# Kernel tuning notes

Measured on AMD Instinct MI355X. Metric: run time of the kernel, lower is better.

## Reference

```python
"""One inference step of a hybrid flow-matching backbone (Hymba-style parallel head groups).

Each trunk layer: sandwich-RMSNorm + adaLN modulated token mixing, where one combined input
projection feeds two parallel head groups (bidirectional chunkwise mLSTM, 8 heads x 128, and a
multi-scale centred-pooling mixer, 4 channel groups x 256 with windows 2/4/8/16), whose outputs
are concatenated into one output projection; then a sandwich-normalised adaLN-modulated
squared-ReLU MLP (hidden 4*D_MODEL).

Group (i), context pass: context tokens read only context tokens, modulated by c_ctx, scans
start from zero state. Group (ii), denoising step: latent tokens (flattened GRID_W-wide grid),
modulated by c; each mLSTM direction's latent scan starts from the cached final context state of
that direction; pooling windows stay inside a grid row and never see context tokens.

Inputs:
  x_prompt (BATCH, SEQ, D_MODEL), x_sample (DEC_BATCH, DEC_SEQ, D_MODEL), c (DEC_BATCH, D_MODEL)
  state_C (DEC_BATCH, DEPTH, 2, N_HEADS, HEAD_DIM, HEAD_DIM)  stabilised mLSTM matrix memory [fwd, bwd]
  state_n (DEC_BATCH, DEPTH, 2, N_HEADS, HEAD_DIM)            stabilised normaliser vector
  state_m (DEC_BATCH, DEPTH, 2, N_HEADS)                      log-scale stabiliser
  c_ctx (D_MODEL,) and per-layer weights (leading DEPTH axis).
Returns (y_prompt, y_sample, new_state_C, new_state_n, new_state_m):
  y_prompt (BATCH, SEQ, D_MODEL), y_sample (DEC_BATCH, DEC_SEQ, D_MODEL),
  new_state_C (BATCH, DEPTH, 2, N_HEADS, HEAD_DIM, HEAD_DIM), new_state_n (BATCH, DEPTH, 2, N_HEADS, HEAD_DIM),
  new_state_m (BATCH, DEPTH, 2, N_HEADS)  -- final context-scan states of each direction.
Memory convention: h = q^T C / max(|q.n|, exp(-m)) with C stored as (key_dim, value_dim).
"""
import jax, jax.numpy as jnp
from jax import lax

D_MODEL = 2048
BATCH = 16
SEQ = 256
DEPTH = 1
DEC_BATCH = 8
DEC_SEQ = 2048

GRID_W = 64
MLSTM_WIDTH = D_MODEL // 2
N_HEADS = 8
HEAD_DIM = MLSTM_WIDTH // N_HEADS
POOL_WIDTH = D_MODEL - MLSTM_WIDTH
POOL_WINDOWS = (2, 4, 8, 16)
N_POOL_GROUPS = len(POOL_WINDOWS)
POOL_GROUP_DIM = POOL_WIDTH // N_POOL_GROUPS
N_GATES = 4
PROJ_WIDTH = 4 * MLSTM_WIDTH + N_GATES * N_HEADS + POOL_WIDTH
D_FF = 4 * D_MODEL
CHUNK = 128
N_MOD = 6
EPS = 1e-6


def _rmsnorm(x, w):
    xf = x.astype(jnp.float32)
    xf = xf * lax.rsqrt(jnp.mean(xf * xf, axis=-1, keepdims=True) + EPS)
    return (xf * w.astype(jnp.float32)).astype(x.dtype)


def _adaln(cond, ada_w, ada_b):
    mod = jax.nn.silu(cond) @ ada_w + ada_b
    return mod.reshape(cond.shape[0], N_MOD, D_MODEL)


def _mlstm_scan(q, k, v, li, lf, C0, n0, m0):
    """Chunkwise-parallel stabilised mLSTM, one direction.
    q,k,v (B,T,H,Dh) f32; li (log input gate), lf (log forget gate) (B,T,H);
    C0 (B,H,Dh,Dh), n0 (B,H,Dh), m0 (B,H). Returns h (B,T,H,Dh) and final (C, n, m)."""
    B, T, H, Dh = q.shape
    nc = T // CHUNK

    def to_chunks(a):
        a = a.reshape((B, nc, CHUNK, H) + a.shape[3:])
        return jnp.moveaxis(a, (1, 3), (0, 2))

    mask = jnp.tril(jnp.ones((CHUNK, CHUNK), dtype=bool))

    def step(carry, xs):
        C, n, m = carry
        qc, kc, vc, lic, lfc = xs
        b = jnp.cumsum(lfc, axis=-1)
        dmat = jnp.where(mask, b[..., :, None] - b[..., None, :] + lic[..., None, :], -jnp.inf)
        m_inter = b + m[..., None]
        m_t = jnp.maximum(m_inter, jnp.max(dmat, axis=-1))
        s = jnp.einsum('bhtd,bhsd->bhts', qc, kc) * jnp.exp(dmat - m_t[..., None])
        g = jnp.exp(m_inter - m_t)
        num = g[..., None] * jnp.einsum('bhtd,bhde->bhte', qc, C) + jnp.einsum('bhts,bhse->bhte', s, vc)
        den = g * jnp.einsum('bhtd,bhd->bht', qc, n) + jnp.sum(s, axis=-1)
        h = num / jnp.maximum(jnp.abs(den), jnp.exp(-m_t))[..., None]
        b_last = b[..., -1]
        decay = b_last[..., None] - b + lic
        m_new = jnp.maximum(b_last + m, jnp.max(decay, axis=-1))
        wk = kc * jnp.exp(decay - m_new[..., None])[..., None]
        g_state = jnp.exp(b_last + m - m_new)
        C_new = g_state[..., None, None] * C + jnp.einsum('bhsd,bhse->bhde', wk, vc)
        n_new = g_state[..., None] * n + jnp.sum(wk, axis=2)
        return (C_new, n_new, m_new), h

    (C, n, m), h = lax.scan(step, (C0, n0, m0),
                            (to_chunks(q), to_chunks(k), to_chunks(v), to_chunks(li), to_chunks(lf)))
    h = jnp.moveaxis(h, (0, 2), (1, 3)).reshape(B, T, H, Dh)
    return h, C, n, m


def _mlstm_bidir(q, k, v, gates, C0, n0, m0):
    li_f = gates[:, :, 0]
    lf_f = jax.nn.log_sigmoid(gates[:, :, 1])
    li_b = gates[:, :, 2]
    lf_b = jax.nn.log_sigmoid(gates[:, :, 3])
    rev = lambda a: jnp.flip(a, axis=1)
    h_f, Cf, nf, mf = _mlstm_scan(q, k, v, li_f, lf_f, C0[:, 0], n0[:, 0], m0[:, 0])
    h_b, Cb, nb, mb = _mlstm_scan(rev(q), rev(k), rev(v), rev(li_b), rev(lf_b), C0[:, 1], n0[:, 1], m0[:, 1])
    h = h_f + rev(h_b)
    return h, jnp.stack([Cf, Cb], axis=1), jnp.stack([nf, nb], axis=1), jnp.stack([mf, mb], axis=1)


def _centred_pool_minus_self(x, window):
    L = x.shape[-2]
    xf = x.astype(jnp.float32)
    cs = jnp.cumsum(xf, axis=-2)
    cs = jnp.concatenate([jnp.zeros_like(cs[..., :1, :]), cs], axis=-2)
    t = jnp.arange(L)
    lo = jnp.maximum(t - window // 2, 0)
    hi = jnp.minimum(t + window // 2, L)
    total = jnp.take(cs, hi, axis=-2) - jnp.take(cs, lo, axis=-2)
    mean = total / (hi - lo).astype(jnp.float32)[:, None]
    return (mean - xf).astype(x.dtype)


def _pool_mixer(u, pool_w, pool_scale, grid_w):
    B, L, _ = u.shape
    if grid_w is not None:
        rows = L // grid_w
        u = u.reshape(B, rows, grid_w, POOL_WIDTH)
    groups = [_centred_pool_minus_self(u[..., gi * POOL_GROUP_DIM:(gi + 1) * POOL_GROUP_DIM], w)
              for gi, w in enumerate(POOL_WINDOWS)]
    p = jnp.stack(groups, axis=-2)
    y = jnp.einsum('...gc,gcd->...gd', p, pool_w).reshape(B, L, POOL_WIDTH)
    return y * pool_scale


def _layer(x, mod, C0, n0, m0, w_in, gate_bias, mlstm_norm_w, pool_w, pool_scale, w_out, norm_w, w1, w2, grid_w):
    B, T, _ = x.shape
    shift_a, scale_a, gate_a, shift_f, scale_f, gate_f = [mod[:, i][:, None, :] for i in range(N_MOD)]
    h = _rmsnorm(x, norm_w[0]) * (1 + scale_a) + shift_a
    proj = h @ w_in
    M = MLSTM_WIDTH
    q, k, v, o, g, u = jnp.split(proj, [M, 2 * M, 3 * M, 4 * M, 4 * M + N_GATES * N_HEADS], axis=-1)
    f32 = jnp.float32
    q = q.reshape(B, T, N_HEADS, HEAD_DIM).astype(f32) * (HEAD_DIM ** -0.5)
    k = k.reshape(B, T, N_HEADS, HEAD_DIM).astype(f32)
    v = v.reshape(B, T, N_HEADS, HEAD_DIM).astype(f32)
    gates = g.reshape(B, T, N_GATES, N_HEADS).astype(f32) + gate_bias.astype(f32)
    hm, C, n, m = _mlstm_bidir(q, k, v, gates, C0.astype(f32), n0.astype(f32), m0.astype(f32))
    hm = _rmsnorm(hm, mlstm_norm_w.reshape(N_HEADS, HEAD_DIM)).astype(x.dtype)
    hm = hm.reshape(B, T, M) * jax.nn.sigmoid(o)
    hp = _pool_mixer(u, pool_w, pool_scale, grid_w)
    mix = jnp.concatenate([hm, hp], axis=-1) @ w_out
    x = x + gate_a * _rmsnorm(mix, norm_w[1])
    h = _rmsnorm(x, norm_w[2]) * (1 + scale_f) + shift_f
    y = jnp.square(jax.nn.relu(h @ w1)) @ w2
    x = x + gate_f * _rmsnorm(y, norm_w[3])
    return x, C, n, m


def setup_inputs(seed: int = 0) -> dict:
    key = jax.random.key(seed)
    ks = jax.random.split(key, 20)
    nrm = jax.random.normal
    f32 = jnp.float32
    x_prompt = nrm(ks[0], (BATCH, SEQ, D_MODEL), f32)
    x_sample = nrm(ks[1], (DEC_BATCH, DEC_SEQ, D_MODEL), f32)
    c = nrm(ks[2], (DEC_BATCH, D_MODEL), f32)
    state_C = 0.5 * nrm(ks[3], (DEC_BATCH, DEPTH, 2, N_HEADS, HEAD_DIM, HEAD_DIM), f32)
    state_n = 0.5 * nrm(ks[4], (DEC_BATCH, DEPTH, 2, N_HEADS, HEAD_DIM), f32)
    state_m = 0.5 * nrm(ks[5], (DEC_BATCH, DEPTH, 2, N_HEADS), f32)
    c_ctx = nrm(ks[6], (D_MODEL,), f32)
    w_in = nrm(ks[7], (DEPTH, D_MODEL, PROJ_WIDTH), f32) * D_MODEL ** -0.5
    ib = 0.1 * nrm(ks[8], (DEPTH, 2, N_HEADS), f32)
    fb = jnp.linspace(3.0, 6.0, N_HEADS, dtype=f32) + 0.1 * nrm(ks[9], (DEPTH, 2, N_HEADS), f32)
    gate_bias = jnp.stack([ib[:, 0], fb[:, 0], ib[:, 1], fb[:, 1]], axis=1)
    mlstm_norm_w = 1.0 + 0.1 * nrm(ks[10], (DEPTH, MLSTM_WIDTH), f32)
    pool_w = nrm(ks[11], (DEPTH, N_POOL_GROUPS, POOL_GROUP_DIM, POOL_GROUP_DIM), f32) * POOL_GROUP_DIM ** -0.5
    pool_scale = 1.0 + 0.1 * nrm(ks[12], (DEPTH, POOL_WIDTH), f32)
    w_out = nrm(ks[13], (DEPTH, MLSTM_WIDTH + POOL_WIDTH, D_MODEL), f32) * (MLSTM_WIDTH + POOL_WIDTH) ** -0.5
    ada_w = nrm(ks[14], (DEPTH, D_MODEL, N_MOD * D_MODEL), f32) * (0.5 * D_MODEL ** -0.5)
    ada_b = 0.02 * nrm(ks[15], (DEPTH, N_MOD * D_MODEL), f32)
    norm_w = 1.0 + 0.1 * nrm(ks[16], (DEPTH, 4, D_MODEL), f32)
    w1 = nrm(ks[17], (DEPTH, D_MODEL, D_FF), f32) * D_MODEL ** -0.5
    w2 = nrm(ks[18], (DEPTH, D_FF, D_MODEL), f32) * D_FF ** -0.5
    return {"x_prompt": x_prompt, "x_sample": x_sample, "c": c,
            "state_C": state_C, "state_n": state_n, "state_m": state_m,
            "c_ctx": c_ctx, "w_in": w_in, "gate_bias": gate_bias, "mlstm_norm_w": mlstm_norm_w,
            "pool_w": pool_w, "pool_scale": pool_scale, "w_out": w_out,
            "ada_w": ada_w, "ada_b": ada_b, "norm_w": norm_w, "w1": w1, "w2": w2}


def reference(x_prompt, x_sample, c, state_C, state_n, state_m, c_ctx, w_in, gate_bias, mlstm_norm_w,
              pool_w, pool_scale, w_out, ada_w, ada_b, norm_w, w1, w2):
    B = x_prompt.shape[0]
    yp = x_prompt
    ys = x_sample
    new_C, new_n, new_m = [], [], []
    for layer in range(DEPTH):
        params = (w_in[layer], gate_bias[layer], mlstm_norm_w[layer], pool_w[layer], pool_scale[layer],
                  w_out[layer], norm_w[layer], w1[layer], w2[layer])
        mod_ctx = _adaln(c_ctx[None, :], ada_w[layer], ada_b[layer])
        C0 = jnp.zeros((B, 2, N_HEADS, HEAD_DIM, HEAD_DIM), jnp.float32)
        n0 = jnp.zeros((B, 2, N_HEADS, HEAD_DIM), jnp.float32)
        m0 = jnp.zeros((B, 2, N_HEADS), jnp.float32)
        yp, Cc, nc_, mc = _layer(yp, mod_ctx, C0, n0, m0, *params, None)
        new_C.append(Cc)
        new_n.append(nc_)
        new_m.append(mc)
        mod_lat = _adaln(c, ada_w[layer], ada_b[layer])
        ys, _, _, _ = _layer(ys, mod_lat, state_C[:, layer], state_n[:, layer], state_m[:, layer], *params, GRID_W)
    new_state_C = jnp.stack(new_C, axis=1)
    new_state_n = jnp.stack(new_n, axis=1)
    new_state_m = jnp.stack(new_m, axis=1)
    return (yp, ys, new_state_C, new_state_n, new_state_m)
```

## Files before the change

kernel.hip:

```cpp
#include <hip/hip_runtime.h>
#include <cstdio>
#include <cstdint>

#ifndef MK_N_LAUNCHES
#define MK_N_LAUNCHES 1
#endif

namespace pg8 {
#define PG8_LAS __attribute__((address_space(3)))
typedef unsigned short bf16_t;
typedef short bf16x8 __attribute__((ext_vector_type(8)));
typedef float f32x4 __attribute__((ext_vector_type(4)));
typedef unsigned u32x4 __attribute__((ext_vector_type(4)));
typedef unsigned u32x2 __attribute__((ext_vector_type(2)));
typedef int v8i __attribute__((ext_vector_type(8)));
typedef int v4i __attribute__((ext_vector_type(4)));
typedef short s16x16a __attribute__((ext_vector_type(16), aligned(16)));
constexpr int BM = 256, BK = 64, HALF = 128, HTB = HALF * BK * 2, STAGE_BYTES = 8 * HTB, NXCD = 8, WGM = 8;

__host__ __device__ __forceinline__ int lds_byte(int r, int c) { const int st = (r >> 4) * 2 + (c >> 5), rr = r & 15, cc = c & 31, ob = rr * 64 + cc * 2; return st * 1024 + (ob ^ (((ob >> 9) & 1) << 5)); }
__host__ __device__ __forceinline__ void stage_rc(int b, int& R, int& C) { const int st = b / 1024, sb = b % 1024, swz = sb ^ (((sb >> 9) & 1) << 5); R = (st >> 1) * 16 + swz / 64; C = (st & 1) * 32 + (swz % 64) / 2; }
__host__ __device__ __forceinline__ int perm32(int rho) { const int n = rho >> 4, i = rho & 15; return 8 * (i >> 2) + 4 * n + (i & 3); }

struct Unit { int pm, pn, ka, kb; };
// ... 599 lines not shown
#pragma unroll
        for (int i = 0; i < 5; ++i) if (i < 4 || lr == 0) { v2u o; o.x = pk2(accC[i][0], accC[i][1]); o.y = pk2(accC[i][2], accC[i][3]); *(LAS v2u*)(CT + (16 * i + lr) * KLD + 16 * w + 4 * lq) = o; } }
    constexpr bool LDR = (w < 4); constexpr int NKL = LDR ? 8 : 0, NVL = LDR ? 4 : 0;
    const int krow = (tid & 255) >> 4, kch = tid & 15, vrow = (tid & 255) >> 3, vch = tid & 7;
    v4u kv[8], vv[4]; bf16x8 bq[4], bqn[4]; v4u hold[2];
#pragma unroll
    for (int i = 0; i < 4; ++i) { bqn[i] = (bf16x8){0, 0, 0, 0, 0, 0, 0, 0}; hold[i >> 1] = (v4u){0u, 0u, 0u, 0u}; }
    {
#pragma unroll
        for (int i = 0; i < NKL; ++i) { const int s = krow + 16 * i, stok = dir ? T - 1 - s : s; kv[i] = *(const GAS v4u*)(PROJ + (size_t)(seqbase + stok) * PROJ_LD + 1024 + h * DH + kch * 8); }
#pragma unroll
        for (int i = 0; i < NVL; ++i) { const int s = vrow + 32 * i, stok = dir ? T - 1 - s : s; vv[i] = *(const GAS v4u*)(PROJ + (size_t)(seqbase + stok) * PROJ_LD + 2048 + h * DH + 64 * eh + vch * 8); }
        const int qtok = dir ? T - 1 - (16 * tt + lr) : 16 * tt + lr; const bf16* qrow = PROJ + (size_t)(seqbase + qtok) * PROJ_LD + h * DH + 8 * lq;
#pragma unroll
        for (int kk = 0; kk < 4; ++kk) bq[kk] = *(const GAS bf16x8*)(qrow + 32 * kk); }
    if constexpr (LDR) asm volatile("" :: "v"(kv[0]), "v"(kv[1]), "v"(kv[2]), "v"(kv[3]), "v"(kv[4]), "v"(kv[5]), "v"(kv[6]), "v"(kv[7]), "v"(vv[0]), "v"(vv[1]), "v"(vv[2]), "v"(vv[3]));
    asm volatile("" :: "v"(bq[0]), "v"(bq[1]), "v"(bq[2]), "v"(bq[3]));
    const bf16x8 ones = (lr == 0) ? (bf16x8){0x3F80, 0x3F80, 0x3F80, 0x3F80, 0x3F80, 0x3F80, 0x3F80, 0x3F80} : (bf16x8){0, 0, 0, 0, 0, 0, 0, 0};
    for (int c = 0; c < nc; ++c) {
        const int buf = c & 1;
        LAS bf16* Kb = (LAS bf16*)(F.lds + ML_KB + buf * ML_KB_SZ); LAS bf16* Vb = (LAS bf16*)(F.lds + ML_VB + buf * ML_VB_SZ);
        const LAS bf16* CTb = (const LAS bf16*)(F.lds + ML_CT + buf * ML_CT_SZ);
        const LAS float* gb = (const LAS float*)(F.lds + ML_G + buf * ML_G_SZ); const LAS float* sc = (const LAS float*)(F.lds + ML_SC + buf * 16);
#pragma unroll
        for (int i = 0; i < NKL; ++i) *(LAS v4u*)(Kb + (krow + 16 * i) * KLD + kch * 8) = kv[i];
#pragma unroll
        for (int i = 0; i < NVL; ++i) { LAS bf16* vd = Vb + (vrow + 32 * i) * VLD + 32 * (vch >> 2) + 4 * (vch & 3);
            *(LAS v2u*)vd = (v2u){vv[i].x, vv[i].y}; *(LAS v2u*)(vd + 16) = (v2u){vv[i].z, vv[i].w}; }
        __syncthreads();
        const bool more = (c + 1 < nc);
        const int t = 16 * tt + lr;
        const int cn = more ? c + 1 : c, cp = c > 0 ? c - 1 : 0;
        GatePre gpre; gpre.gi0 = 0.f; gpre.gi1 = 0.f; gpre.gf0 = 0.f; gpre.gf1 = 0.f;
        if (w == 0) gpre = gate_load(GATES, seqbase, T, dir, cn, lane, gi_col, gf_col);
#define ML_VM_ST do { const int tok = dir ? T - 1 - (cp * 128 + t) : cp * 128 + t; bf16* hp = F_HDIR + ((size_t)dir * NTOK + seqbase + tok) * MW + h * DH + 64 * eh + 8 * lq; \
            *(GAS v4u*)hp = hold[0]; *(GAS v4u*)(hp + 32) = hold[1]; } while (0)
#define ML_VM_K(i0) do { if constexpr (LDR) { _Pragma("unroll") for (int i = (i0); i < (i0) + 2; ++i) { const int s = cn * 128 + krow + 16 * i, stok = dir ? T - 1 - s : s; \
            kv[i] = *(const GAS v4u*)(PROJ + (size_t)(seqbase + stok) * PROJ_LD + 1024 + h * DH + kch * 8); } } } while (0)
#define ML_VM_V(i0) do { if constexpr (LDR) { _Pragma("unroll") for (int i = (i0); i < (i0) + 2; ++i) { const int s = cn * 128 + vrow + 32 * i, stok = dir ? T - 1 - s : s; \
            vv[i] = *(const GAS v4u*)(PROJ + (size_t)(seqbase + stok) * PROJ_LD + 2048 + h * DH + 64 * eh + vch * 8); } } } while (0)
#define ML_VM_Q(k0) do { const int qtok = dir ? T - 1 - (cn * 128 + t) : cn * 128 + t; const bf16* qrow = PROJ + (size_t)(seqbase + qtok) * PROJ_LD + h * DH + 8 * lq; \
            _Pragma("unroll") for (int kk = (k0); kk < (k0) + 2; ++kk) bqn[kk] = *(const GAS bf16x8*)(qrow + 32 * kk); } while (0)
        const float Mt = gb[128 + t], mt = gb[256 + t], Mlast = gb[128 + 127], mcur = sc[0];
#define ML_SB __builtin_amdgcn_sched_barrier(0)
#define ML_LOADK(dst, kk) do { _Pragma("unroll") for (int si = 0; si < 8; ++si) if (si <= tt) dst[si] = *(const LAS bf16x8*)(Kb + (16 * si + lr) * KLD + 32 * (kk) + 8 * lq); } while (0)
#define ML_MMAK(src, kk) do { _Pragma("unroll") for (int si = 0; si < 8; ++si) if (si <= tt) st[si] = __builtin_amdgcn_mfma_f32_16x16x32_bf16(src[si], bq[kk], st[si], 0, 0, 0); } while (0)
#define ML_LOADC(dst, kk) do { _Pragma("unroll") for (int i = 0; i < 5; ++i) dst[i] = *(const LAS bf16x8*)(CTb + (16 * i + lr) * KLD + 32 * (kk) + 8 * lq); } while (0)
#define ML_MMAC(src, kk) do { _Pragma("unroll") for (int i = 0; i < 5; ++i) nm[i] = __builtin_amdgcn_mfma_f32_16x16x32_bf16(src[i], bq[kk], nm[i], 0, 0, 0); } while (0)
#define ML_LOADV(vf, ak, wa, wb, kk) do { _Pragma("unroll") for (int i = 0; i < 4; ++i) vf[i] = tr_pair(Vb + (32 * (kk) + 4 * lq + q4) * VLD + 16 * i + 4 * p4, VLD); \
            ak = tr_pair(Kb + (32 * (kk) + 4 * lq + q4) * KLD + 16 * w + 4 * p4, KLD); \
            wa = *(const LAS f32x4*)(gb + 384 + 32 * (kk) + 4 * lq); wb = *(const LAS f32x4*)(gb + 384 + 32 * (kk) + 16 + 4 * lq); } while (0)
#define ML_KSTEP(vf, ak, wa, wb, kk) do { \
            if (2 * (kk) <= tt) { \
                _Pragma("unroll") for (int i = 0; i < 4; ++i) nm[i] = __builtin_amdgcn_mfma_f32_16x16x32_bf16(vf[i], bp[kk], nm[i], 0, 0, 0); \
                nm[4] = __builtin_amdgcn_mfma_f32_16x16x32_bf16(ones, bp[kk], nm[4], 0, 0, 0); } \
            const v4u ar = __builtin_bit_cast(v4u, ak); \
            const v4u aw = (v4u){pk2(bflo(ar[0]) * wa[0], bfhi(ar[0]) * wa[1]), pk2(bflo(ar[1]) * wa[2], bfhi(ar[1]) * wa[3]), pk2(bflo(ar[2]) * wb[0], bfhi(ar[2]) * wb[1]), pk2(bflo(ar[3]) * wb[2], bfhi(ar[3]) * wb[3])}; \
            const bf16x8 akw = __builtin_bit_cast(bf16x8, aw); \
            _Pragma("unroll") for (int i = 0; i < 4; ++i) accC[i] = __builtin_amdgcn_mfma_f32_16x16x32_bf16(akw, vf[i], accC[i], 0, 0, 0); \
            accC[4] = __builtin_amdgcn_mfma_f32_16x16x32_bf16(akw, ones, accC[4], 0, 0, 0); } while (0)
        f32x4 st[8], nm[5];
#pragma unroll
        for (int si = 0; si < 8; ++si) st[si] = (f32x4){0.f, 0.f, 0.f, 0.f};
#pragma unroll
        for (int i = 0; i < 5; ++i) nm[i] = (f32x4){0.f, 0.f, 0.f, 0.f};
        bf16x8 va[4], vb[4], aka, akb; f32x4 waa, wba, wab, wbb; f32x4 av[8];
        {
            bf16x8 fa[8], fb[8];
            ML_LOADK(fa, 0); ML_SB; ML_LOADK(fb, 1); ML_SB; ML_MMAK(fa, 0); ML_VM_K(0); ML_SB; ML_LOADK(fa, 2); ML_SB; ML_MMAK(fb, 1); ML_VM_K(2); ML_SB; ML_LOADK(fb, 3); ML_SB; ML_MMAK(fa, 2); ML_VM_K(4); ML_SB;
            ML_LOADC(fa, 0); ML_SB; ML_MMAK(fb, 3); ML_VM_K(6); ML_SB; ML_LOADC(fb, 1); ML_SB; ML_MMAC(fa, 0); ML_VM_V(0); ML_VM_Q(0); ML_SB; ML_LOADC(fa, 2); ML_SB; ML_MMAC(fb, 1); ML_VM_V(2); ML_VM_Q(2); ML_SB; ML_LOADC(fb, 3); ML_SB; ML_MMAC(fa, 2); ML_VM_ST; ML_SB;
            ML_LOADV(va, aka, waa, wba, 0);
#pragma unroll
            for (int si = 0; si < 8; ++si) if (si <= tt) av[si] = *(const LAS f32x4*)(gb + 16 * si + 4 * lq);
            ML_SB; ML_MMAC(fb, 3); ML_SB;
        }
        const float gt = __expf(mcur - Mt), gs = __expf(mcur - Mlast);
#pragma unroll
        for (int i = 0; i < 5; ++i) { nm[i] = nm[i] * gt; accC[i] = accC[i] * gs; }
        const float Mt2 = Mt * 1.44269504089f;
#pragma unroll
        for (int si = 0; si < 8; ++si) if (si <= tt) {
#pragma unroll
            for (int r = 0; r < 4; ++r) { const float p = st[si][r] * __builtin_amdgcn_exp2f(av[si][r] - Mt2); st[si][r] = (si < tt || 4 * lq + r <= lr) ? p : 0.f; } }
        bf16x8 bp[4];
#pragma unroll
        for (int kk = 0; kk < 4; ++kk) { const v4u pw = (v4u){pk2(st[2 * kk][0], st[2 * kk][1]), pk2(st[2 * kk][2], st[2 * kk][3]), pk2(st[2 * kk + 1][0], st[2 * kk + 1][1]), pk2(st[2 * kk + 1][2], st[2 * kk + 1][3])};
            bp[kk] = __builtin_bit_cast(bf16x8, pw); }
        ML_SB; ML_LOADV(vb, akb, wab, wbb, 1); ML_SB; ML_KSTEP(va, aka, waa, wba, 0); ML_SB;
        ML_LOADV(va, aka, waa, wba, 2); ML_SB; ML_KSTEP(vb, akb, wab, wbb, 1); ML_SB;
        ML_LOADV(vb, akb, wab, wbb, 3); ML_SB; ML_KSTEP(va, aka, waa, wba, 2); ML_SB;
        ML_KSTEP(vb, akb, wab, wbb, 3); ML_SB;
#undef ML_SB
#undef ML_VM_ST
#undef ML_VM_K
#undef ML_VM_V
#undef ML_VM_Q
#undef ML_LOADK
#undef ML_MMAK
#undef ML_LOADC
#undef ML_MMAC
#undef ML_LOADV
#undef ML_KSTEP
        const float den = __shfl(nm[4][0], lr);
        const float inv = 1.f / fmaxf(fabsf(den), __expf(-mt));
#pragma unroll
        for (int a = 0; a < 2; ++a) hold[a] = (v4u){pk2(nm[2 * a][0] * inv, nm[2 * a][1] * inv), pk2(nm[2 * a][2] * inv, nm[2 * a][3] * inv), pk2(nm[2 * a + 1][0] * inv, nm[2 * a + 1][1] * inv), pk2(nm[2 * a + 1][2] * inv, nm[2 * a + 1][3] * inv)};
        { LAS bf16* CTn = (LAS bf16*)(F.lds + ML_CT + (buf ^ 1) * ML_CT_SZ);
#pragma unroll
            for (int i = 0; i < 5; ++i) if (i < 4 || lr == 0) { v2u o; o.x = pk2(accC[i][0], accC[i][1]); o.y = pk2(accC[i][2], accC[i][3]); *(LAS v2u*)(CTn + (16 * i + lr) * KLD + 16 * w + 4 * lq) = o; } }
        if (more && w == 0) mchain = gate_finish(gpre, bias_i, bias_f, mchain, (LAS float*)(F.lds + ML_G + (buf ^ 1) * ML_G_SZ), (LAS float*)(F.lds + ML_SC + (buf ^ 1) * 16), lane);
#pragma unroll
        for (int kk = 0; kk < 4; ++kk) bq[kk] = bqn[kk];
    }
    { const int t = 16 * tt + lr, tok = dir ? T - 1 - ((nc - 1) * 128 + t) : (nc - 1) * 128 + t;
        bf16* hp = F_HDIR + ((size_t)dir * NTOK + seqbase + tok) * MW + h * DH + 64 * eh + 8 * lq;
        *(GAS v4u*)hp = hold[0]; *(GAS v4u*)(hp + 32) = hold[1]; }
    if (!path) {
        const int l2 = fresh_lane(), lr2 = l2 & 15, lq2 = l2 >> 4;
        float* oC = F_out + (size_t)NTOK * D + (size_t)sidx * DH * DH;
#pragma unroll
        for (int i = 0; i < 4; ++i)
#pragma unroll
            for (int r = 0; r < 4; ++r) oC[(size_t)(16 * w + 4 * lq2 + r) * DH + 64 * eh + ML_EP(i, lr2)] = accC[i][r];
        if (eh == 0) {
            float* oN = F_out + (size_t)NTOK * D + (size_t)16 * 2 * NH * DH * DH + (size_t)sidx * DH;
            if (lr2 == 0) {
#pragma unroll
                for (int r = 0; r < 4; ++r) oN[16 * w + 4 * lq2 + r] = accC[4][r]; }
            if (w == 0 && l2 == 0) F_out[(size_t)NTOK * D + (size_t)16 * 2 * NH * DH * DH + (size_t)16 * 2 * NH * DH + sidx] = mchain;
        }
    }
    __syncthreads();
}
__device__ __forceinline__ void p3_mlstm(Frame& F) {
    for (int u = F.vcu; u < 768; u += F.G) {
        const int path = u < 256 ? 1 : 0, id = path ? u : u - 256, b = id >> 5, h = (id >> 2) & 7, dir = (id >> 1) & 1, eh = id & 1;
        switch (F.wave) {
            case 0: mlstm_unit<0>(F, path, b, h, dir, eh); break;
            case 1: mlstm_unit<1>(F, path, b, h, dir, eh); break;
            case 2: mlstm_unit<2>(F, path, b, h, dir, eh); break;
            case 3: mlstm_unit<3>(F, path, b, h, dir, eh); break;
            case 4: mlstm_unit<7>(F, path, b, h, dir, eh); break;
            case 5: mlstm_unit<6>(F, path, b, h, dir, eh); break;
            case 6: mlstm_unit<5>(F, path, b, h, dir, eh); break;
            default: mlstm_unit<4>(F, path, b, h, dir, eh); break;
        }
    }
}
constexpr float HMIX_SCALE = 16.f;
__device__ __forceinline__ void p4_combine(Frame& F) {
    const int lane = fresh_lane();
    const int c0 = 16 * lane;
    const int bx = blockIdx.x; int r_lo, r_hi;
    if (F.G == 256) { r_lo = bx < 64 ? 74 * bx : 4736 + 82 * (bx - 64); r_hi = r_lo + (bx < 64 ? 74 : 82); } else { const int rp = (NTOK + F.G - 1) / F.G; r_lo = min(NTOK, bx * rp); r_hi = min(NTOK, r_lo + rp); }
    for (int m = r_lo + F.wave; m < r_hi; m += NWAVES) {
        const GAS v4u* pf = (const GAS v4u*)(F_HDIR + (size_t)m * MW + c0);
        const GAS v4u* pb = (const GAS v4u*)(F_HDIR + ((size_t)NTOK + m) * MW + c0);
        const GAS v4u* po = (const GAS v4u*)(F_PROJ + (size_t)m * PROJ_LD + 3072 + c0);
        float hv[16], ov[16]; float ss = 0.f;
#pragma unroll
        for (int i = 0; i < 2; ++i) { const v4u a = pf[i], bb = pb[i], o = po[i];
#pragma unroll
            for (int j = 0; j < 4; ++j) { const float x0 = bflo(a[j]) + bflo(bb[j]), x1 = bfhi(a[j]) + bfhi(bb[j]); hv[8 * i + 2 * j] = x0; hv[8 * i + 2 * j + 1] = x1; ss += x0 * x0 + x1 * x1;
                ov[8 * i + 2 * j] = bflo(o[j]); ov[8 * i + 2 * j + 1] = bfhi(o[j]); } }
        ss += __shfl_xor(ss, 1); ss += __shfl_xor(ss, 2); ss += __shfl_xor(ss, 4);
        const float rstd = rsqrtf(ss * (1.f / DH) + EPS);
        float yv[16];
#pragma unroll
        for (int j = 0; j < 16; ++j) { const float y = hv[j] * rstd * F_mnw[c0 + j] / (1.f + __expf(-ov[j])) * HMIX_SCALE; yv[j] = fminf(fmaxf(y, -448.f), 448.f); }
        int ow[4];
#pragma unroll
        for (int j = 0; j < 4; ++j) { const int w = __builtin_amdgcn_cvt_pk_fp8_f32(yv[4 * j], yv[4 * j + 1], 0, false); ow[j] = __builtin_amdgcn_cvt_pk_fp8_f32(yv[4 * j + 2], yv[4 * j + 3], w, true); }
        *(GAS v4u*)((unsigned char*)F_RB + (size_t)m * D + c0) = (v4u){(unsigned)ow[0], (unsigned)ow[1], (unsigned)ow[2], (unsigned)ow[3]};
    }
}
template <int WIN> __device__ __forceinline__ void pool_rows(const bf16* ub, unsigned char* pb, int ldo, int rbase, int L) {
    constexpr int HALFW = WIN / 2, NR = 16 + WIN;
#pragma unroll 1
    for (int rb = 0; rb < 4; ++rb) {
        const int r0 = rbase + 16 * rb, seg0 = (r0 / L) * L, tp0 = r0 - seg0;
        unsigned x[NR];
#pragma unroll
        for (int i = 0; i < NR; ++i) { const int tp = tp0 - HALFW + i; const int tc = min(max(tp, 0), L - 1); x[i] = *(const GAS unsigned*)(ub + (size_t)(seg0 + tc) * PROJ_LD); }
        float s0 = 0.f, s1 = 0.f;
#pragma unroll
        for (int q = 0; q < WIN; ++q) { const int tq = tp0 - HALFW + q; const float ok = (tq >= 0 && tq < L) ? 1.f : 0.f; s0 += ok * bflo(x[q]); s1 += ok * bfhi(x[q]); }
#pragma unroll
        for (int i = 0; i < 16; ++i) { const int tp = tp0 + i;
            if (i > 0) { const int te = tp + HALFW - 1, tl = tp - HALFW - 1; const float oke = (te < L) ? 1.f : 0.f, okl = (tl >= 0) ? 1.f : 0.f;
                s0 += oke * bflo(x[i + WIN - 1]) - okl * bflo(x[i - 1]); s1 += oke * bfhi(x[i + WIN - 1]) - okl * bfhi(x[i - 1]); }
            const int lo = max(tp - HALFW, 0), hi = min(tp + HALFW, L); const float inv = 1.f / (float)(hi - lo);
            { const float y0 = (s0 * inv - bflo(x[i + HALFW])) * HMIX_SCALE, y1 = (s1 * inv - bfhi(x[i + HALFW])) * HMIX_SCALE;
              *(GAS unsigned short*)(pb + (size_t)(r0 + i) * ldo) = (unsigned short)__builtin_amdgcn_cvt_pk_fp8_f32(fminf(fmaxf(y0, -448.f), 448.f), fminf(fmaxf(y1, -448.f), 448.f), 0, false); } }
    }
}
__device__ __forceinline__ void p4_pool_unit(Frame& F, int pm, int g) {
    const int L = pm < 16 ? 256 : 64;
    const int rbase = (F.tid >> 7) * 64, ch = F.tid & 127;
    const bf16* ub = F_PROJ + (size_t)pm * 256 * PROJ_LD + 4096 + 256 * g + 2 * ch;
    unsigned char* pb = (unsigned char*)F_RB + (size_t)pm * 256 * D + 1024 + 256 * g + 2 * ch;
    if (g == 0) pool_rows<2>(ub, pb, D, rbase, L); else if (g == 1) pool_rows<4>(ub, pb, D, rbase, L); else if (g == 2) pool_rows<8>(ub, pb, D, rbase, L); else pool_rows<16>(ub, pb, D, rbase, L);
}
__device__ __forceinline__ f32x4 bf4(v2u w) { return (f32x4){bflo(w.x), bfhi(w.x), bflo(w.y), bfhi(w.y)}; }
__device__ __forceinline__ float sq4(f32x4 v) { return (v.x * v.x + v.y * v.y) + (v.z * v.z + v.w * v.w); }
__device__ __forceinline__ void p6_norm(Frame& F) {
    const int lane = fresh_lane();
    const bf16* MIX = F_HDIR; const bf16* MIX1 = F_MIX1;
    LAS f32x4* pA = (LAS f32x4*)(F.lds); LAS f32x4* pB = pA + D / 4; LAS f32x4* pC = pB + D / 4;
    const int rpw = (NTOK + F.G - 1) / F.G, r_lo = F.vcu * rpw, r_hi = min(NTOK, r_lo + rpw);
    int cur = r_lo; RowSeg sg;
    while (next_seg(cur, r_hi, sg)) {
        const float* mod = F_MOD + (size_t)sg.mr * 12288;
        for (int i = F.tid; i < D / 4; i += NWAVES * 64) { const f32x4 w1 = *(const f32x4*)(F_norm_w + D + 4 * i), ga = *(const f32x4*)(mod + 2 * D + 4 * i), w2 = *(const f32x4*)(F_norm_w + 2 * D + 4 * i), sc = *(const f32x4*)(mod + 4 * D + 4 * i);
            pA[i] = ga * w1; pB[i] = w2 * (sc + 1.f); pC[i] = *(const f32x4*)(mod + 3 * D + 4 * i); }
        __syncthreads();
        for (int m = sg.lo + F.wave; m < sg.hi; m += NWAVES) {
            f32x4 v[8]; v2u mm[8];
            { const GAS f32x4* xr = (const GAS f32x4*)xrow_ptr(F, m) + lane; const GAS v2u* mr = (const GAS v2u*)(MIX + (size_t)m * D) + lane;
#pragma unroll
                for (int j = 0; j < 8; ++j) { v[j] = __builtin_nontemporal_load(xr + 64 * j); mm[j] = __builtin_nontemporal_load(mr + 64 * j); } }
            f32x4 mx[8]; float sq = 0.f;
#pragma unroll
            for (int j = 0; j < 8; ++j) mx[j] = bf4(mm[j]);
            if (m >= TAIL_PM0 * 256) { const GAS v2u* m1 = (const GAS v2u*)(MIX1 + (size_t)(m - TAIL_PM0 * 256) * D) + lane;
#pragma unroll
                for (int j = 0; j < 8; ++j) mx[j] = mx[j] + bf4(m1[64 * j]); }
#pragma unroll
            for (int j = 0; j < 8; ++j) sq += sq4(mx[j]);
            const float rstd1 = rsqrtf(wave_sum(sq) * (1.f / D) + EPS);
            float s = 0.f;
#pragma unroll
            for (int j = 0; j < 8; ++j) { v[j] = v[j] + pA[lane + 64 * j] * (mx[j] * rstd1); s += sq4(v[j]); }
            const float rstd2 = rsqrtf(wave_sum(s) * (1.f / D) + EPS);
            GAS v2u* xrow = (GAS v2u*)(F_out + (size_t)m * D) + lane;
            GAS unsigned* o8 = (GAS unsigned*)((unsigned char*)F_RB + (size_t)m * D) + lane;
#pragma unroll
            for (int j = 0; j < 8; ++j) { v2u xo; xo.x = pk2(v[j].x, v[j].y); xo.y = pk2(v[j].z, v[j].w); xrow[64 * j] = xo;
                const f32x4 h = (v[j] * rstd2 * pB[lane + 64 * j] + pC[lane + 64 * j]) * H2_SCALE;
                int w = __builtin_amdgcn_cvt_pk_fp8_f32(fminf(fmaxf(h.x, -448.f), 448.f), fminf(fmaxf(h.y, -448.f), 448.f), 0, false);
                w = __builtin_amdgcn_cvt_pk_fp8_f32(fminf(fmaxf(h.z, -448.f), 448.f), fminf(fmaxf(h.w, -448.f), 448.f), w, true); o8[64 * j] = (unsigned)w; }
        }
        __syncthreads();
    }
}
__device__ __forceinline__ void p9_final(Frame& F) {
    const int lane = fresh_lane();
    const bf16* Y1 = F_Y1;
    LAS f32x4* pA = (LAS f32x4*)(F.lds);
    const int rpw = (NTOK + F.G - 1) / F.G, r_lo = F.vcu * rpw, r_hi = min(NTOK, r_lo + rpw);
    int cur = r_lo; RowSeg sg;
    while (next_seg(cur, r_hi, sg)) {
        const float* mod = F_MOD + (size_t)sg.mr * 12288;
        for (int i = F.tid; i < D / 4; i += NWAVES * 64) pA[i] = *(const f32x4*)(mod + 5 * D + 4 * i) * *(const f32x4*)(F_norm_w + 3 * D + 4 * i);
        __syncthreads();
        for (int mb = sg.lo + 2 * F.wave; mb < sg.hi; mb += 2 * NWAVES) {
            v2u xx[2][8]; v2u yy[2][8];
#pragma unroll
            for (int q = 0; q < 2; ++q) { const int m = min(mb + q, sg.hi - 1);
                const GAS v2u* xr = (const GAS v2u*)(F_out + (size_t)m * D) + lane; const GAS v2u* yr = (const GAS v2u*)(F_RB + (size_t)m * D) + lane;
#pragma unroll
                for (int j = 0; j < 8; ++j) { xx[q][j] = __builtin_nontemporal_load(xr + 64 * j); yy[q][j] = __builtin_nontemporal_load(yr + 64 * j); } }
#pragma unroll
            for (int q = 0; q < 2; ++q) { const int m = min(mb + q, sg.hi - 1);
                f32x4 yv[8]; float sq = 0.f;
#pragma unroll
                for (int j = 0; j < 8; ++j) yv[j] = bf4(yy[q][j]);
                if (m >= TAIL_PM0 * 256) { const GAS v2u* y1 = (const GAS v2u*)(Y1 + (size_t)(m - TAIL_PM0 * 256) * D) + lane;
#pragma unroll
                    for (int j = 0; j < 8; ++j) yv[j] = yv[j] + bf4(y1[64 * j]); }
#pragma unroll
                for (int j = 0; j < 8; ++j) sq += sq4(yv[j]);
                const float rstd = rsqrtf(wave_sum(sq) * (1.f / D) + EPS);
                if (mb + q < sg.hi) {
                    GAS f32x4* orow = (GAS f32x4*)(F_out + (size_t)m * D) + lane;
#pragma unroll
                    for (int j = 0; j < 8; ++j) orow[64 * j] = bf4(xx[q][j]) + pA[lane + 64 * j] * (yv[j] * rstd); } }
        }
        __syncthreads();
    }
}

__global__ void __launch_bounds__(NWAVES * 64, 2) hymba_fwd(Args args) {
    extern __shared__ __attribute__((aligned(16))) unsigned char lds[];
    Frame F;
    F.lds = (LAS unsigned char*)lds;
    F.MISC = (volatile LAS unsigned*)(F.lds + MISC_OFF);
    F.tid = threadIdx.x; F.lane = F.tid & 63; F.wave = __builtin_amdgcn_readfirstlane(F.tid >> 6);
    F.G = gridDim.x; { const int bx = blockIdx.x; F.vcu = (F.G % 8 == 0) ? (bx % 8) * (F.G / 8) + bx / 8 : bx; }
    F.a = &args;
    for (int u = F.tid; u < (LDS_BYTES - LDSCTL_OFF) / 4; u += NWAVES * 64) ((LAS unsigned*)(F.lds + LDSCTL_OFF))[u] = 0u;
    __syncthreads();
    XcdBarrier bar; bar.bar = (unsigned*)(F_ctl + CW_BAR); bar.x = 0; bar.st = nullptr;
    if (N_LAUNCHES != PER_PHASE) bar = xcd_barrier_post((unsigned*)(F_ctl + CW_BAR) + args.li * XCD_BAR_WORDS, F.MISC + 8);
#define GRID_BAR(seam) do { if (N_LAUNCHES == PER_PHASE) { if (F.tid == 0) __hip_atomic_store(F_ctl + CW_TMO, 0xBADBA0u | (unsigned)(seam), RLX_AGENT); } else { xcd_barrier(bar); } } while (0)
    const int lo = args.ph_lo, hi = args.ph_hi;
#ifndef PH_MASK
#define PH_MASK 0x3ff
#endif
#ifndef REP_MASK
#define REP_MASK 0
#endif
#define REPS(k) ((((REP_MASK) >> (k)) & 1) ? 2 : 1)
#define IN(k) ((((PH_MASK) >> (k)) & 1) && lo <= (k) && (k) < hi)
#define BOTH(k) (IN(k) && IN((k) + 1))

    if (IN(0)) { for (int rep = 0; rep < REPS(0); ++rep) { p0_mod_gemv(F); p0_transposes(F, 0, F.vcu, F.G); if (BOTH(0)) GRID_BAR(0); } }
    if (IN(1)) { for (int rep = 0; rep < REPS(1); ++rep) { p1_h1(F); if (BOTH(1)) GRID_BAR(1); } }
    if (IN(2)) {
        pg8::Gemm g{F_RB, F_WinT, D, D, D, 0x7F7F7F7Fu}; pg8::StaticOrder S; S.init(NTOK, WIN_ROWS, F.G, (int)blockIdx.x);
        pg8::EpiProj E{F_PROJ, F_GATES, NTOK};
        pg8::gemm_phase<pg8::EpiProj, pg8::StaticOrder, true, true>(F.lds + RING_OFF, g, S, E);
        { const int nun = (NTOK / 256) * (WIN_ROWS / 256), rem = nun % F.G;
          if (rem == 0) p0_transposes(F, 1, (int)blockIdx.x, F.G); else if ((int)blockIdx.x >= rem) p0_transposes(F, 1, (int)blockIdx.x - rem, F.G - rem); }
        if (BOTH(2)) GRID_BAR(2);
    }
    if (IN(3)) { for (int rep = 0; rep < REPS(3); ++rep) { p3_mlstm(F); if (BOTH(3)) GRID_BAR(3); } }
    if (IN(4)) { for (int rep = 0; rep < REPS(4); ++rep) {
        p4_combine(F);
        for (int u = blockIdx.x; u < 320; u += F.G) p4_pool_unit(F, u >> 2, u & 3);
        if (BOTH(4)) GRID_BAR(4); }
    }
    if (IN(5)) {
        { pg8::Gemm g{F_RB, F_WoutT, D, D, D, 0x7A7A7A7Au}; pg8::StaticOrder S; S.init(TAIL_PM0 * 256, D, F.G, (int)blockIdx.x);
          pg8::EpiBf16<0, false, false> E{F_HDIR, D, nullptr, 0, 1.f};
          pg8::gemm_phase<pg8::EpiBf16<0, false, false>, pg8::StaticOrder, true, true, true>(F.lds + RING_OFF, g, S, E); }
        { pg8::Gemm g{F_RB, F_WoutT, D / 2, D, D, 0x7A7A7A7Au}; pg8::SplitTail S{TAIL_PM0, TAIL_NM, D / 2, F.G, (int)blockIdx.x};
          pg8::EpiBf16<0, true, false> E{F_HDIR, D, F_MIX1, TAIL_PM0, 1.f};
          pg8::gemm_phase<pg8::EpiBf16<0, true, false>, pg8::SplitTail, true, true, true>(F.lds + RING_OFF, g, S, E); }
        if (BOTH(5)) GRID_BAR(5);
    }
    if (IN(6)) { for (int rep = 0; rep < REPS(6); ++rep) { p6_norm(F); if (BOTH(6)) GRID_BAR(6); } }
    if (IN(7)) {
        static_assert(W1_SCALE * H2_SCALE == 256.f, "sc8 below is 2^-8");
        pg8::Gemm g{F_RB, F_W1T, D, D, D, 0x7B7B7B7Bu}; pg8::StaticOrder S; S.init(NTOK, FF, F.G, (int)blockIdx.x);
        pg8::EpiF8Relu2 E{(unsigned char*)F_HFF, FF};
        pg8::gemm_phase<pg8::EpiF8Relu2, pg8::StaticOrder, true, true, true>(F.lds + RING_OFF, g, S, E);
        if (BOTH(7)) GRID_BAR(7);
    }
    if (IN(8)) {
        { pg8::Gemm g{F_HFF, F_W2T, FF, FF, FF, 0x7C7C7C7Cu}; pg8::StaticOrder S; S.init(TAIL_PM0 * 256, D, F.G, (int)blockIdx.x);
          pg8::EpiBf16<0, false, false> E{F_RB, D, nullptr, 0, 1.f};
          pg8::gemm_phase<pg8::EpiBf16<0, false, false>, pg8::StaticOrder, true, true, true>(F.lds + RING_OFF, g, S, E); }
        { pg8::Gemm g{F_HFF, F_W2T, FF / 2, FF, FF, 0x7C7C7C7Cu}; pg8::SplitTail S{TAIL_PM0, TAIL_NM, FF / 2, F.G, (int)blockIdx.x};
          pg8::EpiBf16<0, true, false> E{F_RB, D, F_Y1, TAIL_PM0, 1.f};
          pg8::gemm_phase<pg8::EpiBf16<0, true, false>, pg8::SplitTail, true, true, true>(F.lds + RING_OFF, g, S, E); }
        if (BOTH(8)) GRID_BAR(8);
    }
    if (IN(9)) { p9_final(F); }
#undef IN
#undef BOTH
}

extern "C" void kernel_launch(void* const* d_in, const int* in_sizes, int n_in, void* d_out, int out_size, void* d_ws, size_t ws_size, hipStream_t stream) {
    static int grid = 0;
    if (grid == 0) {
        if (n_in != 18 || ws_size < WS_END) { fprintf(stderr, "kernel_launch: built for 18 inputs and >= %zu bytes of workspace; got n_in %d, ws %zu; nothing launched\n", (size_t)WS_END, n_in, ws_size); grid = -1; return; }
        int dev = 0, cus = 0, per_cu = 0;
        if (hipGetDevice(&dev) != hipSuccess || hipDeviceGetAttribute(&cus, hipDeviceAttributeMultiprocessorCount, dev) != hipSuccess) { fprintf(stderr, "kernel_launch: device query failed\n"); grid = -1; return; }
        if (hipFuncSetAttribute((const void*)hymba_fwd, hipFuncAttributeMaxDynamicSharedMemorySize, LDS_BYTES) != hipSuccess) { fprintf(stderr, "kernel_launch: hipFuncSetAttribute failed\n"); grid = -1; return; }
        if (hipOccupancyMaxActiveBlocksPerMultiprocessor(&per_cu, (const void*)hymba_fwd, NWAVES * 64, LDS_BYTES) != hipSuccess || per_cu < 1)
            fprintf(stderr, "kernel_launch: note: occupancy query reports %d workgroups per CU\n", per_cu);
        (void)hipGetLastError();
        grid = cus;
    }
    if (grid < 0) return;
    if (hipMemsetAsync((char*)d_ws + WS_CTL, 0, CTL_ZERO_BYTES, stream) != hipSuccess) { fprintf(stderr, "kernel_launch: hipMemsetAsync failed\n"); return; }
    Args a{};
    for (int i = 0; i < 18; ++i) a.in[i] = (const float*)d_in[i];
    a.out = (float*)d_out; a.ws = (unsigned char*)d_ws;
    if (N_LAUNCHES == 1) {
        a.ph_lo = 0; a.ph_hi = PER_PHASE; a.li = 0;
        hipLaunchKernelGGL(hymba_fwd, dim3(grid), dim3(NWAVES * 64), LDS_BYTES, stream, a);
    } else {
        for (int li = 0; li < PER_PHASE; ++li) { a.ph_lo = li; a.ph_hi = li + 1; a.li = 0;
            hipLaunchKernelGGL(hymba_fwd, dim3(grid), dim3(NWAVES * 64), LDS_BYTES, stream, a); }
    }
    const hipError_t le = hipPeekAtLastError();
    if (le != hipSuccess) fprintf(stderr, "kernel_launch: launch failed: %s\n", hipGetErrorName(le));
}
```

Measured before the change: 1.316 ms.

## Rebalance combine/pool phase: two-row batching, wave-level pool items, wider loads

```diff
diff --git a/kernel.hip b/kernel.hip
--- a/kernel.hip
+++ b/kernel.hip
@@ -775,26 +775,37 @@
     const int lane = fresh_lane();
     const int c0 = 16 * lane;
     const int bx = blockIdx.x; int r_lo, r_hi;
-    if (F.G == 256) { r_lo = bx < 64 ? 74 * bx : 4736 + 82 * (bx - 64); r_hi = r_lo + (bx < 64 ? 74 : 82); } else { const int rp = (NTOK + F.G - 1) / F.G; r_lo = min(NTOK, bx * rp); r_hi = min(NTOK, r_lo + rp); }
-    for (int m = r_lo + F.wave; m < r_hi; m += NWAVES) {
-        const GAS v4u* pf = (const GAS v4u*)(F_HDIR + (size_t)m * MW + c0);
-        const GAS v4u* pb = (const GAS v4u*)(F_HDIR + ((size_t)NTOK + m) * MW + c0);
-        const GAS v4u* po = (const GAS v4u*)(F_PROJ + (size_t)m * PROJ_LD + 3072 + c0);
-        float hv[16], ov[16]; float ss = 0.f;
-#pragma unroll
-        for (int i = 0; i < 2; ++i) { const v4u a = pf[i], bb = pb[i], o = po[i];
-#pragma unroll
-            for (int j = 0; j < 4; ++j) { const float x0 = bflo(a[j]) + bflo(bb[j]), x1 = bfhi(a[j]) + bfhi(bb[j]); hv[8 * i + 2 * j] = x0; hv[8 * i + 2 * j + 1] = x1; ss += x0 * x0 + x1 * x1;
-                ov[8 * i + 2 * j] = bflo(o[j]); ov[8 * i + 2 * j + 1] = bfhi(o[j]); } }
-        ss += __shfl_xor(ss, 1); ss += __shfl_xor(ss, 2); ss += __shfl_xor(ss, 4);
-        const float rstd = rsqrtf(ss * (1.f / DH) + EPS);
-        float yv[16];
-#pragma unroll
-        for (int j = 0; j < 16; ++j) { const float y = hv[j] * rstd * F_mnw[c0 + j] / (1.f + __expf(-ov[j])) * HMIX_SCALE; yv[j] = fminf(fmaxf(y, -448.f), 448.f); }
-        int ow[4];
-#pragma unroll
-        for (int j = 0; j < 4; ++j) { const int w = __builtin_amdgcn_cvt_pk_fp8_f32(yv[4 * j], yv[4 * j + 1], 0, false); ow[j] = __builtin_amdgcn_cvt_pk_fp8_f32(yv[4 * j + 2], yv[4 * j + 3], w, true); }
-        *(GAS v4u*)((unsigned char*)F_RB + (size_t)m * D + c0) = (v4u){(unsigned)ow[0], (unsigned)ow[1], (unsigned)ow[2], (unsigned)ow[3]};
+    { const int rp = (NTOK + F.G - 1) / F.G; r_lo = min(NTOK, bx * rp); r_hi = min(NTOK, r_lo + rp); }
+    float wn[16];
+#pragma unroll
+    for (int j = 0; j < 16; ++j) wn[j] = F_mnw[c0 + j] * HMIX_SCALE;
+    for (int m0 = r_lo + F.wave; m0 < r_hi; m0 += 2 * NWAVES) {
+        v4u a[2][2], bb[2][2], o[2][2];
+#pragma unroll
+        for (int q = 0; q < 2; ++q) { const int m = min(m0 + NWAVES * q, r_hi - 1);
+            const GAS v4u* pf = (const GAS v4u*)(F_HDIR + (size_t)m * MW + c0);
+            const GAS v4u* pb = (const GAS v4u*)(F_HDIR + ((size_t)NTOK + m) * MW + c0);
+            const GAS v4u* po = (const GAS v4u*)(F_PROJ + (size_t)m * PROJ_LD + 3072 + c0);
+#pragma unroll
+            for (int i = 0; i < 2; ++i) { a[q][i] = pf[i]; bb[q][i] = pb[i]; o[q][i] = po[i]; } }
+#pragma unroll
+        for (int q = 0; q < 2; ++q) { const int m = m0 + NWAVES * q;
+            float hv[16], ov[16]; float ss = 0.f;
+#pragma unroll
+            for (int i = 0; i < 2; ++i) {
+#pragma unroll
+                for (int j = 0; j < 4; ++j) { const float x0 = bflo(a[q][i][j]) + bflo(bb[q][i][j]), x1 = bfhi(a[q][i][j]) + bfhi(bb[q][i][j]); hv[8 * i + 2 * j] = x0; hv[8 * i + 2 * j + 1] = x1; ss += x0 * x0 + x1 * x1;
+                    ov[8 * i + 2 * j] = bflo(o[q][i][j]); ov[8 * i + 2 * j + 1] = bfhi(o[q][i][j]); } }
+            ss += __shfl_xor(ss, 1); ss += __shfl_xor(ss, 2); ss += __shfl_xor(ss, 4);
+            const float rstd = rsqrtf(ss * (1.f / DH) + EPS);
+            float yv[16];
+#pragma unroll
+            for (int j = 0; j < 16; ++j) { const float y = hv[j] * rstd * wn[j] / (1.f + __expf(-ov[j])); yv[j] = fminf(fmaxf(y, -448.f), 448.f); }
+            int ow[4];
+#pragma unroll
+            for (int j = 0; j < 4; ++j) { const int w = __builtin_amdgcn_cvt_pk_fp8_f32(yv[4 * j], yv[4 * j + 1], 0, false); ow[j] = __builtin_amdgcn_cvt_pk_fp8_f32(yv[4 * j + 2], yv[4 * j + 3], w, true); }
+            if (m < r_hi) *(GAS v4u*)((unsigned char*)F_RB + (size_t)m * D + c0) = (v4u){(unsigned)ow[0], (unsigned)ow[1], (unsigned)ow[2], (unsigned)ow[3]};
+        }
     }
 }
 template <int WIN> __device__ __forceinline__ void pool_rows(const bf16* ub, unsigned char* pb, int ldo, int rbase, int L) {
@@ -802,26 +813,28 @@
 #pragma unroll 1
     for (int rb = 0; rb < 4; ++rb) {
         const int r0 = rbase + 16 * rb, seg0 = (r0 / L) * L, tp0 = r0 - seg0;
-        unsigned x[NR];
-#pragma unroll
-        for (int i = 0; i < NR; ++i) { const int tp = tp0 - HALFW + i; const int tc = min(max(tp, 0), L - 1); x[i] = *(const GAS unsigned*)(ub + (size_t)(seg0 + tc) * PROJ_LD); }
-        float s0 = 0.f, s1 = 0.f;
-#pragma unroll
-        for (int q = 0; q < WIN; ++q) { const int tq = tp0 - HALFW + q; const float ok = (tq >= 0 && tq < L) ? 1.f : 0.f; s0 += ok * bflo(x[q]); s1 += ok * bfhi(x[q]); }
+        v2u x[NR];
+#pragma unroll
+        for (int i = 0; i < NR; ++i) { const int tp = tp0 - HALFW + i; const int tc = min(max(tp, 0), L - 1); x[i] = *(const GAS v2u*)(ub + (size_t)(seg0 + tc) * PROJ_LD); }
+        float s0 = 0.f, s1 = 0.f, s2 = 0.f, s3 = 0.f;
+#pragma unroll
+        for (int q = 0; q < WIN; ++q) { const int tq = tp0 - HALFW + q; const float ok = (tq >= 0 && tq < L) ? 1.f : 0.f; s0 += ok * bflo(x[q].x); s1 += ok * bfhi(x[q].x); s2 += ok * bflo(x[q].y); s3 += ok * bfhi(x[q].y); }
 #pragma unroll
         for (int i = 0; i < 16; ++i) { const int tp = tp0 + i;
-            if (i > 0) { const int te = tp + HALFW - 1, tl = tp - HALFW - 1; const float oke = (te < L) ? 1.f : 0.f, okl = (tl >= 0) ? 1.f : 0.f;
-                s0 += oke * bflo(x[i + WIN - 1]) - okl * bflo(x[i - 1]); s1 += oke * bfhi(x[i + WIN - 1]) - okl * bfhi(x[i - 1]); }
-            const int lo = max(tp - HALFW, 0), hi = min(tp + HALFW, L); const float inv = 1.f / (float)(hi - lo);
-            { const float y0 = (s0 * inv - bflo(x[i + HALFW])) * HMIX_SCALE, y1 = (s1 * inv - bfhi(x[i + HALFW])) * HMIX_SCALE;
-              *(GAS unsigned short*)(pb + (size_t)(r0 + i) * ldo) = (unsigned short)__builtin_amdgcn_cvt_pk_fp8_f32(fminf(fmaxf(y0, -448.f), 448.f), fminf(fmaxf(y1, -448.f), 448.f), 0, false); } }
-    }
-}
-__device__ __forceinline__ void p4_pool_unit(Frame& F, int pm, int g) {
+            if (i > 0) { const int te = tp + HALFW - 1, tl = tp - HALFW - 1; const float oke = (te < L) ? 1.f : 0.f, okl = (tl >= 0) ? 1.f : 0.f; const v2u e = x[i + WIN - 1], l = x[i - 1];
+                s0 += oke * bflo(e.x) - okl * bflo(l.x); s1 += oke * bfhi(e.x) - okl * bfhi(l.x); s2 += oke * bflo(e.y) - okl * bflo(l.y); s3 += oke * bfhi(e.y) - okl * bfhi(l.y); }
+            const int lo = max(tp - HALFW, 0), hi = min(tp + HALFW, L); const float inv = 1.f / (float)(hi - lo); const v2u c = x[i + HALFW];
+            const float y0 = (s0 * inv - bflo(c.x)) * HMIX_SCALE, y1 = (s1 * inv - bfhi(c.x)) * HMIX_SCALE, y2 = (s2 * inv - bflo(c.y)) * HMIX_SCALE, y3 = (s3 * inv - bfhi(c.y)) * HMIX_SCALE;
+            int w = __builtin_amdgcn_cvt_pk_fp8_f32(fminf(fmaxf(y0, -448.f), 448.f), fminf(fmaxf(y1, -448.f), 448.f), 0, false);
+            w = __builtin_amdgcn_cvt_pk_fp8_f32(fminf(fmaxf(y2, -448.f), 448.f), fminf(fmaxf(y3, -448.f), 448.f), w, true);
+            *(GAS unsigned*)(pb + (size_t)(r0 + i) * ldo) = (unsigned)w; }
+    }
+}
+__device__ __forceinline__ void p4_pool_item(Frame& F, int it) {
+    const int rblk = it >> 2, g = it & 3, pm = rblk >> 2, rbase = 64 * (rblk & 3), lane = fresh_lane();
     const int L = pm < 16 ? 256 : 64;
-    const int rbase = (F.tid >> 7) * 64, ch = F.tid & 127;
-    const bf16* ub = F_PROJ + (size_t)pm * 256 * PROJ_LD + 4096 + 256 * g + 2 * ch;
-    unsigned char* pb = (unsigned char*)F_RB + (size_t)pm * 256 * D + 1024 + 256 * g + 2 * ch;
+    const bf16* ub = F_PROJ + (size_t)pm * 256 * PROJ_LD + 4096 + 256 * g + 4 * lane;
+    unsigned char* pb = (unsigned char*)F_RB + (size_t)pm * 256 * D + 1024 + 256 * g + 4 * lane;
     if (g == 0) pool_rows<2>(ub, pb, D, rbase, L); else if (g == 1) pool_rows<4>(ub, pb, D, rbase, L); else if (g == 2) pool_rows<8>(ub, pb, D, rbase, L); else pool_rows<16>(ub, pb, D, rbase, L);
 }
 __device__ __forceinline__ f32x4 bf4(v2u w) { return (f32x4){bflo(w.x), bfhi(w.x), bflo(w.y), bfhi(w.y)}; }
@@ -940,7 +953,8 @@
     if (IN(3)) { for (int rep = 0; rep < REPS(3); ++rep) { p3_mlstm(F); if (BOTH(3)) GRID_BAR(3); } }
     if (IN(4)) { for (int rep = 0; rep < REPS(4); ++rep) {
         p4_combine(F);
-        for (int u = blockIdx.x; u < 320; u += F.G) p4_pool_unit(F, u >> 2, u & 3);
+        for (int it = F.wave * F.G + (int)blockIdx.x; it < 1280; it += NWAVES * F.G) p4_pool_item(F, it);
+        __syncthreads();
         if (BOTH(4)) GRID_BAR(4); }
     }
     if (IN(5)) {
```

After: 1.309 ms. Within noise of the previous version (-0.5%).
